# Kernel optimization log

Measured on AMD Instinct MI355X. Metric: run time of the kernel, lower is better.

## Reference

```python
import jax, jax.numpy as jnp
from jax import lax
import numpy as np

D_MODEL = 1024
BATCH = 8
SEQ = 2048
DEPTH = 4
DEC_BATCH = 128
DEC_SEQ = 4

A_HEADS = 4
A_DK = D_MODEL // A_HEADS
A_DV = D_MODEL // A_HEADS
A_WIDTH = A_HEADS * A_DV
A_CHUNK = 128
B_WIDTH = D_MODEL
B_GROUPS = 4
B_CHUNK = 128
C_WIDTH = D_MODEL
C_BLOCKS = 8
C_BLK = C_WIDTH // C_BLOCKS
CONV_W = 4
LRU_C = 8.0
N_BRANCH = 3
ALPHA = float((2 * DEPTH) ** 0.25)
BETA = float((8 * DEPTH) ** -0.25)
LN_EPS = 1e-5
IN_WIDTH = 5 * A_WIDTH + 2 * A_HEADS + 3 * B_WIDTH + 2 * C_WIDTH + N_BRANCH * D_MODEL
F_OFF = 5 * A_WIDTH + A_HEADS


def _split_points():
    sizes = (A_WIDTH,) * 5 + (A_HEADS,) * 2 + (B_WIDTH,) * 3 + (C_WIDTH,) * 2 + (D_MODEL,) * N_BRANCH
    return [int(s) for s in np.cumsum(sizes)[:-1]]


def layer_norm(x, g, b):
    xf = x.astype(jnp.float32)
    mu = xf.mean(-1, keepdims=True)
    var = jnp.mean(jnp.square(xf - mu), -1, keepdims=True)
    return ((xf - mu) * lax.rsqrt(var + LN_EPS) * g.astype(jnp.float32) + b.astype(jnp.float32)).astype(x.dtype)


def head_norm(h, g):
    mu = h.mean(-1, keepdims=True)
    var = jnp.mean(jnp.square(h - mu), -1, keepdims=True)
    y = (h - mu) * lax.rsqrt(var + LN_EPS) * g.reshape(A_HEADS, A_DV).astype(jnp.float32)
    return y.reshape(h.shape[0], h.shape[1], A_WIDTH)


def mlstm_chunk(carry, inp):
    c0, n0, m0 = carry
    q, k, v, it, lf = inp
    L = q.shape[2]
    b = jnp.cumsum(lf, axis=-1)
    g = it - b
    m = b + jnp.maximum(m0[..., None], lax.cummax(g, axis=2))
    causal = jnp.tril(jnp.ones((L, L), dtype=bool))
    logd = b[..., :, None] + g[..., None, :] - m[..., :, None]
    dmat = jnp.exp(jnp.where(causal, logd, -jnp.inf))
    s = jnp.einsum('bhtd,bhsd->bhts', q, k) * dmat
    inter = jnp.exp(b + m0[..., None] - m)
    num = inter[..., None] * jnp.einsum('bhtd,bhde->bhte', q, c0) + jnp.einsum('bhts,bhse->bhte', s, v)
    den = inter * jnp.einsum('bhtd,bhd->bht', q, n0) + s.sum(-1)
    h = num / jnp.maximum(jnp.abs(den), jnp.exp(-m))[..., None]
    m_new = m[..., -1]
    w = jnp.exp(b[..., -1:] + g - m_new[..., None])
    decay = jnp.exp(b[..., -1] + m0 - m_new)
    c_new = decay[..., None, None] * c0 + jnp.einsum('bhs,bhsd,bhse->bhde', w, k, v)
    n_new = decay[..., None] * n0 + jnp.einsum('bhs,bhsd->bhd', w, k)
    return (c_new, n_new, m_new), h


def mlstm_seq(q, k, v, it, lf, c0, n0, m0):
    bsz, T = q.shape[0], q.shape[1]
    L = min(A_CHUNK, T)
    nch = T // L

    def to_chunks(a):
        a = jnp.swapaxes(a, 1, 2)
        a = a.reshape(a.shape[:2] + (nch, L) + a.shape[3:])
        return jnp.moveaxis(a, 2, 0)

    (c, n, m), h = lax.scan(mlstm_chunk, (c0, n0, m0),
                            (to_chunks(q), to_chunks(k), to_chunks(v), to_chunks(it), to_chunks(lf)))
    h = jnp.moveaxis(h, 0, 2).reshape(bsz, A_HEADS, T, A_DV)
    return jnp.swapaxes(h, 1, 2), c, n, m


def chunk_spatial_gate(u, v, ws, bs):
    bsz, T, _ = v.shape
    Tp = -(-T // B_CHUNK) * B_CHUNK
    vp = jnp.pad(v, ((0, 0), (0, Tp - T), (0, 0)))
    vc = vp.reshape(bsz, Tp // B_CHUNK, B_CHUNK, B_GROUPS, B_WIDTH // B_GROUPS)
    wm = ws * jnp.tril(jnp.ones((B_CHUNK, B_CHUNK), ws.dtype))
    mixed = jnp.einsum('gts,bnsgc->bntgc', wm, vc) + bs.T[None, None, :, :, None]
    mixed = mixed.reshape(bsz, Tp, B_WIDTH)[:, :T]
    return u * mixed


def causal_conv(x, buf, w, b):
    T = x.shape[1]
    xp = jnp.concatenate([buf.astype(x.dtype), x], axis=1)
    y = b + w[0] * xp[:, 0:T]
    for j in range(1, CONV_W):
        y = y + w[j] * xp[:, j:j + T]
    return y, xp[:, -(CONV_W - 1):]


def rg_lru(x, h0, wa, ba, wx, bx, lam, reset_first):
    bsz, T, _ = x.shape
    xf = x.astype(jnp.float32)
    xb = xf.reshape(bsz, T, C_BLOCKS, C_BLK)
    r = jax.nn.sigmoid(jnp.einsum('btni,nij->btnj', xb, wa.astype(jnp.float32)).reshape(bsz, T, C_WIDTH) + ba)
    i = jax.nn.sigmoid(jnp.einsum('btni,nij->btnj', xb, wx.astype(jnp.float32)).reshape(bsz, T, C_WIDTH) + bx)
    log_a = LRU_C * r * jax.nn.log_sigmoid(lam.astype(jnp.float32))
    a = jnp.exp(log_a)
    mult = jnp.sqrt(-jnp.expm1(2.0 * log_a))
    if reset_first:
        mult = mult.at[:, 0].set(1.0)
    bterm = mult * i * xf
    if h0 is not None:
        bterm = bterm.at[:, 0].add(a[:, 0] * h0.astype(jnp.float32))

    def combine(lhs, rhs):
        a1, b1 = lhs
        a2, b2 = rhs
        return a1 * a2, a2 * b1 + b2

    _, h = lax.associative_scan(combine, (a, bterm), axis=1)
    return h, h[:, -1]


def mixer_layer(x, p, c0, n0, m0, conv_buf, h0, reset_first):
    bsz, T, _ = x.shape
    proj = jnp.einsum('btd,de->bte', x, p['w_in']) + p['b_in']
    (q, k, v_a, o_a, z_a, i_pre, f_pre, u_b, v_b, z_b, x_c, z_c,
     g_a, g_b, g_c) = jnp.split(proj, _split_points(), axis=-1)
    f32 = jnp.float32
    qh = q.astype(f32).reshape(bsz, T, A_HEADS, A_DK)
    kh = k.astype(f32).reshape(bsz, T, A_HEADS, A_DK) * (A_DK ** -0.5)
    vh = v_a.astype(f32).reshape(bsz, T, A_HEADS, A_DV)
    it = i_pre.astype(f32)
    lf = jax.nn.log_sigmoid(f_pre.astype(f32))
    h_a, c_new, n_new, m_new = mlstm_seq(qh, kh, vh, it, lf, c0, n0, m0)
    h_a = jax.nn.sigmoid(o_a.astype(f32)).reshape(bsz, T, A_HEADS, A_DV) * h_a
    y_a = (head_norm(h_a, p['mlstm_norm_g']) * jax.nn.silu(z_a.astype(f32))).astype(x.dtype)
    vn = layer_norm(v_b, p['gmlp_ln_g'], p['gmlp_ln_b'])
    y_b = chunk_spatial_gate(u_b, vn, p['gmlp_ws'], p['gmlp_bs']) * jax.nn.silu(z_b)
    xc, conv_new = causal_conv(x_c, conv_buf, p['lru_conv_w'], p['lru_conv_b'])
    h_c, h_last = rg_lru(xc, h0, p['lru_wa'], p['lru_ba'], p['lru_wx'], p['lru_bx'], p['lru_lambda'], reset_first)
    y_c = (h_c * jax.nn.silu(z_c.astype(f32))).astype(x.dtype)
    merged = (jax.nn.sigmoid(g_a) * (y_a @ p['w_proj_a'])
              + jax.nn.sigmoid(g_b) * (y_b @ p['w_proj_b'])
              + jax.nn.sigmoid(g_c) * (y_c @ p['w_proj_c']))
    out = merged @ p['w_out']
    x_new = layer_norm(ALPHA * x + out, p['ln_g'], p['ln_b'])
    return x_new, c_new, n_new, m_new, conv_new, h_last, vn


def setup_inputs(seed: int = 0) -> dict:
    key = jax.random.key(seed)
    ks = jax.random.split(key, 32)
    f32 = jnp.float32
    nrm = lambda k, shape, s: jax.random.normal(k, shape, f32) * s
    b_in = nrm(ks[8], (DEPTH, IN_WIDTH), 0.01)
    f_bias = jnp.linspace(3.0, 6.0, A_HEADS, dtype=f32)[None, :] + nrm(ks[9], (DEPTH, A_HEADS), 0.01)
    b_in = b_in.at[:, F_OFF:F_OFF + A_HEADS].set(f_bias)
    u = jax.random.uniform(ks[10], (DEPTH, C_WIDTH), f32, 0.9, 0.999)
    s = u ** (1.0 / LRU_C)
    lam = jnp.log(s) - jnp.log1p(-s)
    return {
        'x_prompt': nrm(ks[0], (BATCH, SEQ, D_MODEL), 1.0),
        'x_sample': nrm(ks[1], (DEC_BATCH, DEC_SEQ, D_MODEL), 1.0),
        'state_mlstm_c': nrm(ks[2], (DEPTH, DEC_BATCH, A_HEADS, A_DK, A_DV), 0.1),
        'state_mlstm_n': nrm(ks[3], (DEPTH, DEC_BATCH, A_HEADS, A_DK), 0.5),
        'state_mlstm_m': nrm(ks[4], (DEPTH, DEC_BATCH, A_HEADS), 1.0),
        'state_lru_conv': nrm(ks[5], (DEPTH, DEC_BATCH, CONV_W - 1, C_WIDTH), 1.0),
        'state_lru_h': nrm(ks[6], (DEPTH, DEC_BATCH, C_WIDTH), 0.5),
        'w_in': nrm(ks[7], (DEPTH, D_MODEL, IN_WIDTH), D_MODEL ** -0.5),
        'b_in': b_in,
        'mlstm_norm_g': 1.0 + nrm(ks[11], (DEPTH, A_WIDTH), 0.01),
        'gmlp_ln_g': 1.0 + nrm(ks[12], (DEPTH, B_WIDTH), 0.01),
        'gmlp_ln_b': nrm(ks[13], (DEPTH, B_WIDTH), 0.01),
        'gmlp_ws': nrm(ks[14], (DEPTH, B_GROUPS, B_CHUNK, B_CHUNK), 0.5 * B_CHUNK ** -0.5),
        'gmlp_bs': 1.0 + nrm(ks[15], (DEPTH, B_GROUPS, B_CHUNK), 0.01),
        'lru_conv_w': nrm(ks[16], (DEPTH, CONV_W, C_WIDTH), CONV_W ** -0.5),
        'lru_conv_b': nrm(ks[17], (DEPTH, C_WIDTH), 0.01),
        'lru_wa': nrm(ks[18], (DEPTH, C_BLOCKS, C_BLK, C_BLK), C_BLK ** -0.5),
        'lru_ba': nrm(ks[19], (DEPTH, C_WIDTH), 0.01),
        'lru_wx': nrm(ks[20], (DEPTH, C_BLOCKS, C_BLK, C_BLK), C_BLK ** -0.5),
        'lru_bx': nrm(ks[21], (DEPTH, C_WIDTH), 0.01),
        'lru_lambda': lam,
        'w_proj_a': nrm(ks[22], (DEPTH, A_WIDTH, D_MODEL), BETA * A_WIDTH ** -0.5),
        'w_proj_b': nrm(ks[23], (DEPTH, B_WIDTH, D_MODEL), BETA * B_WIDTH ** -0.5),
        'w_proj_c': nrm(ks[24], (DEPTH, C_WIDTH, D_MODEL), BETA * C_WIDTH ** -0.5),
        'w_out': nrm(ks[25], (DEPTH, D_MODEL, D_MODEL), BETA * D_MODEL ** -0.5),
        'ln_g': 1.0 + nrm(ks[26], (DEPTH, D_MODEL), 0.01),
        'ln_b': nrm(ks[27], (DEPTH, D_MODEL), 0.01),
    }


def reference(x_prompt, x_sample, state_mlstm_c, state_mlstm_n, state_mlstm_m, state_lru_conv, state_lru_h,
              w_in, b_in, mlstm_norm_g, gmlp_ln_g, gmlp_ln_b, gmlp_ws, gmlp_bs, lru_conv_w, lru_conv_b,
              lru_wa, lru_ba, lru_wx, lru_bx, lru_lambda, w_proj_a, w_proj_b, w_proj_c, w_out, ln_g, ln_b):
    f32 = jnp.float32
    bp = x_prompt.shape[0]
    xp, xs = x_prompt, x_sample
    cp_l, np_l, mp_l, convp_l, hp_l = [], [], [], [], []
    cs_l, ns_l, ms_l, convs_l, hs_l, vs_l = [], [], [], [], [], []
    for l in range(DEPTH):
        p = {'w_in': w_in[l], 'b_in': b_in[l], 'mlstm_norm_g': mlstm_norm_g[l],
             'gmlp_ln_g': gmlp_ln_g[l], 'gmlp_ln_b': gmlp_ln_b[l], 'gmlp_ws': gmlp_ws[l], 'gmlp_bs': gmlp_bs[l],
             'lru_conv_w': lru_conv_w[l], 'lru_conv_b': lru_conv_b[l], 'lru_wa': lru_wa[l], 'lru_ba': lru_ba[l],
             'lru_wx': lru_wx[l], 'lru_bx': lru_bx[l], 'lru_lambda': lru_lambda[l],
             'w_proj_a': w_proj_a[l], 'w_proj_b': w_proj_b[l], 'w_proj_c': w_proj_c[l],
             'w_out': w_out[l], 'ln_g': ln_g[l], 'ln_b': ln_b[l]}
        xp, c, n, m, conv, h, _ = mixer_layer(
            xp, p,
            jnp.zeros((bp, A_HEADS, A_DK, A_DV), f32), jnp.zeros((bp, A_HEADS, A_DK), f32),
            jnp.zeros((bp, A_HEADS), f32), jnp.zeros((bp, CONV_W - 1, C_WIDTH), xp.dtype), None, True)
        cp_l.append(c); np_l.append(n); mp_l.append(m); convp_l.append(conv); hp_l.append(h)
        xs, c, n, m, conv, h, vn = mixer_layer(
            xs, p,
            state_mlstm_c[l].astype(f32), state_mlstm_n[l].astype(f32), state_mlstm_m[l].astype(f32),
            state_lru_conv[l], state_lru_h[l], False)
# ... rest of the reference not shown
```

## Files before the change

### kernel.hip

```cpp
#include <hip/hip_runtime.h>
#include <hip/hip_cooperative_groups.h>
#include <cstdio>
#include <cstdint>
namespace cg = cooperative_groups;

typedef unsigned short bf16_t;
typedef short bf16x8 __attribute__((ext_vector_type(8)));
typedef short s16x4 __attribute__((ext_vector_type(4)));
typedef float f32x4 __attribute__((ext_vector_type(4)));
#define LDSP(T) __attribute__((address_space(3))) T*

constexpr int D = 1024, NPR = 16384, NSM = 512, MT = 16896, NL = 4, SEQ = 2048;
constexpr int INW = 13320, NPJ = 13312;
constexpr int C_Q = 0, C_K = 1024, C_V = 2048, C_O = 3072, C_ZA = 4096, C_UB = 5120, C_VB = 6144, C_ZB = 7168,
              C_XC = 8192, C_ZC = 9216, C_GA = 10240;
constexpr float ALPHA = 1.6817928305074292f;
constexpr float EPS = 1e-5f;
constexpr int LDS_TOTAL = 150 * 1024;
#ifndef DUP_PHASE
#define DUP_PHASE -1
#endif
#define GSYNC xcd_barrier(xb)
#define REP(k) for (int rep_ = 0; rep_ < ((DUP_PHASE == (k)) ? 2 : 1); ++rep_)

// ... 31 lines not shown
constexpr size_t O_MS = O_NS + (size_t)NL * 128 * 4 * 256;
constexpr size_t O_CONVS = O_MS + (size_t)NL * 128 * 4;
constexpr size_t O_HS = O_CONVS + (size_t)NL * 128 * 3 * 1024;
constexpr size_t O_VS = O_HS + (size_t)NL * 128 * 1024;
constexpr size_t O_END = O_VS + (size_t)NL * 128 * 4 * 1024;

enum { I_XP = 0, I_XS, I_SC, I_SN, I_SM, I_SCONV, I_SH, I_WIN, I_BIN, I_NORMG, I_GLNG, I_GLNB, I_GWS, I_GBS, I_CONVW,
       I_CONVB, I_WA, I_BA, I_WX, I_BX, I_LAM, I_WPA, I_WPB, I_WPC, I_WOUT, I_LNG, I_LNB };

struct Params {
  const float* in[27];
  float* out;
  char* ws;
};

__device__ __forceinline__ bf16_t f2bf(float f) {
  unsigned u = __float_as_uint(f);
  u += 0x7fffu + ((u >> 16) & 1u);
  return (bf16_t)(u >> 16);
}
__device__ __forceinline__ float bf2f(bf16_t h) { return __uint_as_float(((unsigned)h) << 16); }
__device__ __forceinline__ unsigned pk2(float a, float b) {
  unsigned r;
  asm("v_cvt_pk_bf16_f32 %0, %1, %2" : "=v"(r) : "v"(a), "v"(b));
  return r;
}
__device__ __forceinline__ float bflo(unsigned u) { return __uint_as_float(u << 16); }
__device__ __forceinline__ float bfhi(unsigned u) { return __uint_as_float(u & 0xffff0000u); }
__device__ __forceinline__ float sigm(float x) { return __builtin_amdgcn_rcpf(1.f + __expf(-x)); }
__device__ __forceinline__ float silu(float x) { return x * sigm(x); }
__device__ __forceinline__ float logsig(float x) { return fminf(x, 0.f) - log1pf(__expf(-fabsf(x))); }
__device__ __forceinline__ float shf(float v, int src) {
  return __int_as_float(__builtin_amdgcn_ds_bpermute(src << 2, __float_as_int(v)));
}
#define SHX(v, o) shf((v), lane ^ (o))
#define SHU(v, o) shf((v), (lane >= (o)) ? lane - (o) : lane)
__device__ __forceinline__ float wave_sum_l(float v, int lane) {
#pragma unroll
  for (int o = 1; o < 64; o <<= 1) v += shf(v, lane ^ o);
  return v;
}
#define wave_sum(v) wave_sum_l((v), lane)
__device__ __forceinline__ f32x4 mfma16(bf16x8 a, bf16x8 b, f32x4 c) {
  return __builtin_amdgcn_mfma_f32_16x16x32_bf16(a, b, c, 0, 0, 0);
}
__device__ __forceinline__ bf16x8 frag_t(const bf16_t* T, int stride, int r0, int k0, int lane) {
  const int fr = lane & 15, fq = lane >> 4;
  const bf16_t* q = T + (k0 + fq * 8 + (fr >> 2)) * stride + r0 + (fr & 3) * 4;
  s16x4 a = __builtin_amdgcn_ds_read_tr16_b64_v4i16((LDSP(s16x4))q);
  s16x4 b = __builtin_amdgcn_ds_read_tr16_b64_v4i16((LDSP(s16x4))(q + 4 * stride));
  bf16x8 r = {a[0], a[1], a[2], a[3], b[0], b[1], b[2], b[3]};
  return r;
}
__device__ __forceinline__ void unpack8(uint4 v, float* f) {
  f[0] = bflo(v.x); f[1] = bfhi(v.x); f[2] = bflo(v.y); f[3] = bfhi(v.y);
  f[4] = bflo(v.z); f[5] = bfhi(v.z); f[6] = bflo(v.w); f[7] = bfhi(v.w);
}
__device__ __forceinline__ uint4 pack8(const float* f) {
  uint4 o; o.x = pk2(f[0], f[1]); o.y = pk2(f[2], f[3]); o.z = pk2(f[4], f[5]); o.w = pk2(f[6], f[7]);
  return o;
}

__device__ __forceinline__ int otid() { int t = threadIdx.x; asm volatile("" : "+v"(t)); return t; }

__device__ __forceinline__ void tconv_item(const float* src, int lds_, bf16_t* dst, int ldd, int k0, int n0s, int n0d,
                                           float* scr, int lane) {
#pragma unroll 8
  for (int i = 0; i < 32; ++i) {
    const int kk = 2 * i + (lane >> 5);
    scr[kk * 33 + (lane & 31)] = src[(size_t)(k0 + kk) * lds_ + n0s + (lane & 31)];
  }
  const int c = lane & 7;
#pragma unroll
  for (int j = 0; j < 4; ++j) {
    const int n = (lane >> 3) + 8 * j;
    const float* t = scr + (8 * c) * 33 + n;
    uint4 o;
    o.x = pk2(t[0 * 33], t[1 * 33]); o.y = pk2(t[2 * 33], t[3 * 33]);
    o.z = pk2(t[4 * 33], t[5 * 33]); o.w = pk2(t[6 * 33], t[7 * 33]);
    *(uint4*)(dst + (size_t)(n0d + n) * ldd + k0 + 8 * c) = o;
  }
}

__device__ __forceinline__ void phase_convert(const Params& p, char* smem, int l_lo, int l_hi) {
  const int tid = otid(), lane = tid & 63, wid = tid >> 6;
  float* scr = (float*)smem + wid * (64 * 33);
  constexpr int N_IN = NL * 16 * 416, N_PJ = NL * 4 * 16 * 32, N_LR = NL * 2 * 8 * 8;
  for (int it = blockIdx.x * 8 + wid; it < N_IN + N_PJ + N_LR; it += gridDim.x * 8) {
    int r = it;
    if (r < N_IN) {
      int l = r / (16 * 416), q = r % (16 * 416), kt = q / 416, nt = q % 416;
      if (l < l_lo || l >= l_hi) continue;
      int n0d = nt * 32, n0s = n0d + (n0d >= 5120 ? 8 : 0);
      tconv_item(p.in[I_WIN] + (size_t)l * D * INW, INW, (bf16_t*)(p.ws + W_WTIN) + (size_t)l * NPJ * D, D, kt * 64, n0s,
                 n0d, scr, lane);
      continue;
    }
    r -= N_IN;
    if (r < N_PJ) {
      int lm = r >> 9, q = r & 511, kt = q >> 5, nt = q & 31, l = lm >> 2, mat = lm & 3;
      if (l < l_lo || l >= l_hi) continue;
      const float* src = p.in[I_WPA + mat] + (size_t)l * D * D;
      tconv_item(src, D, (bf16_t*)(p.ws + W_WTP) + (size_t)lm * D * D, D, kt * 64, nt * 32, nt * 32, scr, lane);
      continue;
    }
    r -= N_PJ;
    {
      int q = r & 7, lmn = r >> 3, n = lmn & 7, mat = (lmn >> 3) & 1, l = lmn >> 4;
      if (l < l_lo || l >= l_hi) continue;
      const float* src = p.in[mat ? I_WX : I_WA] + (size_t)(l * 8 + n) * 16384;
      tconv_item(src, 128, (bf16_t*)(p.ws + W_WTL) + (size_t)((l * 2 + mat) * 8 + n) * 16384, 128, (q >> 2) * 64,
                 (q & 3) * 32, (q & 3) * 32, scr, lane);
    }
  }
  __syncthreads();
  if (l_lo != 0) return;
  bf16_t* wm = (bf16_t*)(p.ws + W_WM);
  const float* gws = p.in[I_GWS];
  for (int idx = blockIdx.x * 512 + otid(); idx < NL * 4 * 128 * 128; idx += gridDim.x * 512) {
    int t = (idx >> 7) & 127, s = idx & 127;
    wm[idx] = f2bf(s <= t ? gws[idx] : 0.f);
  }
}

__device__ __forceinline__ void row_pass(const Params& p, int l, char* smem) {
  const int tid = otid(), lane = tid & 63, wid = tid >> 6;
  float* sWg = (float*)smem;
  if (l < NL) {
    const float* w = p.in[I_WIN] + (size_t)l * D * INW;
    for (int idx = tid; idx < 8192; idx += 512) {
      int j = idx >> 10, k = idx & 1023;
      sWg[idx] = w[(size_t)k * INW + 5120 + j];
    }
  }
  __syncthreads();
  bf16_t* XB = (bf16_t*)(p.ws + W_XB);
  float* XF = (float*)(p.ws + W_XF);
  const float* PRE = (const float*)(p.ws + W_PRE);
  float* GATE = (float*)(p.ws + W_GATE);
  for (int r = blockIdx.x * 8 + wid; r < MT; r += gridDim.x * 8) {
    float4 v[4];
    if (l == 0) {
      const float* src = r < NPR ? p.in[I_XP] + (size_t)r * D : p.in[I_XS] + (size_t)(r - NPR) * D;
#pragma unroll
      for (int i = 0; i < 4; ++i) v[i] = ((const float4*)src)[lane + 64 * i];
    } else {
      const float* src = PRE + (size_t)r * D;
      float s = 0.f;
#pragma unroll
      for (int i = 0; i < 4; ++i) { v[i] = ((const float4*)src)[lane + 64 * i]; s += (v[i].x + v[i].y) + (v[i].z + v[i].w); }
      const float mean = wave_sum(s) * (1.f / D);
      float s2 = 0.f;
#pragma unroll
      for (int i = 0; i < 4; ++i) {
        v[i].x -= mean; v[i].y -= mean; v[i].z -= mean; v[i].w -= mean;
        s2 += (v[i].x * v[i].x + v[i].y * v[i].y) + (v[i].z * v[i].z + v[i].w * v[i].w);
      }
      const float rstd = rsqrtf(wave_sum(s2) * (1.f / D) + EPS);
      const float4* g4 = (const float4*)(p.in[I_LNG] + (size_t)(l - 1) * D);
      const float4* b4 = (const float4*)(p.in[I_LNB] + (size_t)(l - 1) * D);
      float* dst = (l == NL) ? p.out + O_Y + (size_t)r * D : XF + (size_t)r * D;
#pragma unroll
      for (int i = 0; i < 4; ++i) {
        float4 g = g4[lane + 64 * i], b = b4[lane + 64 * i];
        v[i].x = v[i].x * rstd * g.x + b.x; v[i].y = v[i].y * rstd * g.y + b.y;
        v[i].z = v[i].z * rstd * g.z + b.z; v[i].w = v[i].w * rstd * g.w + b.w;
        ((float4*)dst)[lane + 64 * i] = v[i];
      }
    }
    if (l < NL) {
#pragma unroll
      for (int i = 0; i < 4; ++i) {
        uint2 o; o.x = pk2(v[i].x, v[i].y); o.y = pk2(v[i].z, v[i].w);
        ((uint2*)(XB + (size_t)r * D))[lane + 64 * i] = o;
      }
      float ga[8];
#pragma unroll
      for (int j = 0; j < 8; ++j) {
        float a = 0.f;
#pragma unroll
        for (int i = 0; i < 4; ++i) {
          float4 w = ((const float4*)(sWg + j * 1024))[lane + 64 * i];
          a += v[i].x * w.x + v[i].y * w.y + v[i].z * w.z + v[i].w * w.w;
        }
        ga[j] = wave_sum(a);
      }
      if (lane == 0) {
        const float* bi = p.in[I_BIN] + (size_t)l * INW + 5120;
        float4 o0 = {ga[0] + bi[0], ga[1] + bi[1], ga[2] + bi[2], ga[3] + bi[3]};
        float4 o1 = {ga[4] + bi[4], ga[5] + bi[5], ga[6] + bi[6], ga[7] + bi[7]};
        ((float4*)(GATE + (size_t)r * 8))[0] = o0;
        ((float4*)(GATE + (size_t)r * 8))[1] = o1;
      }
    }
  }
  __syncthreads();
}

constexpr int KD = 1024, BK = 64, HALF = 128, HTB = HALF * BK * 2;
// ... 255 lines not shown
      const int swz = ((srow & 3) << 1) | (srow & 8);
#pragma unroll
      for (int n2 = 0; n2 < 8; ++n2) {
        const int ch = ((wc * 128 + n2 * 16) >> 3) + ((fr & 3) >> 1);
        const char* va = sV + srow * 512 + ((ch ^ swz) << 4) + (fr & 1) * 8;
        s16x4 a = __builtin_amdgcn_ds_read_tr16_b64_v4i16((LDSP(s16x4))va);
        s16x4 bq = __builtin_amdgcn_ds_read_tr16_b64_v4i16((LDSP(s16x4))(va + 4 * 512));
        bf16x8 vf = {a[0], a[1], a[2], a[3], bq[0], bq[1], bq[2], bq[3]};
        oacc[0][n2] = mfma16(vf, pf0, oacc[0][n2]);
        oacc[1][n2] = mfma16(vf, pf1, oacc[1][n2]);
      }
    }
  }
  __syncthreads();
#undef FL_ISSUE
  float dn[2];
#pragma unroll
  for (int m = 0; m < 2; ++m) {
    float v = den[m];
    v += SHX(v, 16); v += SHX(v, 32);
    if (fq == 0) sRed[wc * 128 + wr * 32 + m * 16 + fr] = v;
  }
  __syncthreads();
#pragma unroll
  for (int m = 0; m < 2; ++m) {
    const int tl = wr * 32 + m * 16 + fr;
    float d = sRed[tl] + sRed[128 + tl];
    dn[m] = 1.f / fmaxf(fabsf(d), EM[qi * 128 + tl]);
  }
  float s1[2] = {0.f, 0.f}, s2[2] = {0.f, 0.f};
#pragma unroll
  for (int m = 0; m < 2; ++m) {
    const size_t row = rowbase + qi * 128 + wr * 32 + m * 16 + fr;
#pragma unroll
    for (int n2 = 0; n2 < 8; ++n2) {
      const int col = h * 256 + wc * 128 + n2 * 16 + fq * 4;
      const uint2 ov = *(const uint2*)(P + row * NPJ + C_O + col);
      const float o[4] = {bflo(ov.x), bfhi(ov.x), bflo(ov.y), bfhi(ov.y)};
#pragma unroll
      for (int r = 0; r < 4; ++r) {
        float hv = oacc[m][n2][r] * dn[m] * sigm(o[r]);
        oacc[m][n2][r] = hv;
        s1[m] += hv; s2[m] += hv * hv;
      }
    }
  }
#pragma unroll
  for (int m = 0; m < 2; ++m) {
    float a = s1[m], q = s2[m];
    a += SHX(a, 16); a += SHX(a, 32);
    q += SHX(q, 16); q += SHX(q, 32);
    if (fq == 0) { sRed[256 + wc * 128 + wr * 32 + m * 16 + fr] = a; sRed[512 + wc * 128 + wr * 32 + m * 16 + fr] = q; }
  }
  __syncthreads();
  bf16_t* Y0 = (bf16_t*)(p.ws + W_Y);
  const float* ng = p.in[I_NORMG] + (size_t)l * D;
#pragma unroll
  for (int m = 0; m < 2; ++m) {
    const int tl = wr * 32 + m * 16 + fr;
    const float mean = (sRed[256 + tl] + sRed[256 + 128 + tl]) * (1.f / 256.f);
    const float var = (sRed[512 + tl] + sRed[512 + 128 + tl]) * (1.f / 256.f) - mean * mean;
    const float rstd = rsqrtf(fmaxf(var, 0.f) + EPS);
    const size_t row = rowbase + qi * 128 + tl;
#pragma unroll
    for (int n2 = 0; n2 < 8; ++n2) {
      const int col = h * 256 + wc * 128 + n2 * 16 + fq * 4;
      const uint2 zv = *(const uint2*)(P + row * NPJ + C_ZA + col);
      const float4 g4 = *(const float4*)(ng + col);
      const float z[4] = {bflo(zv.x), bfhi(zv.x), bflo(zv.y), bfhi(zv.y)};
      const float gg[4] = {g4.x, g4.y, g4.z, g4.w};
      float y[4];
#pragma unroll
      for (int r = 0; r < 4; ++r) y[r] = (oacc[m][n2][r] - mean) * rstd * gg[r] * silu(z[r]);
      uint2 o; o.x = pk2(y[0], y[1]); o.y = pk2(y[2], y[3]);
      *(uint2*)(Y0 + row * D + col) = o;
    }
  }
  __syncthreads();
}

__device__ __forceinline__ void mlstm_final(const Params& p, int l, int bh, int dq, char* smem) {
  const int tid = otid(), lane = tid & 63, wid = tid >> 6, fr = lane & 15, fq = lane >> 4, wr = wid >> 2, wc = wid & 3;
  const int b = bh >> 2, h = bh & 3;
  bf16_t* sKw = (bf16_t*)smem;
  bf16_t* sV = (bf16_t*)(smem + 18432);
  float* sW = (float*)(smem + 18432 + 69632);
  const bf16_t* P = (const bf16_t*)(p.ws + W_P);
  const float* G = (const float*)(p.ws + W_G) + (size_t)bh * SEQ;
  const float mxl = ((const float*)(p.ws + W_MX))[(size_t)bh * SEQ + SEQ - 1];
  const size_t rowbase = (size_t)b * SEQ;
  f32x4 acc[2][4];
#pragma unroll
  for (int m = 0; m < 2; ++m)
#pragma unroll
    for (int n = 0; n < 4; ++n) acc[m][n] = f32x4{0.f, 0.f, 0.f, 0.f};
  float nacc = 0.f;
#pragma unroll 1
  for (int ch = 0; ch < 16; ++ch) {
    if (tid < 128) sW[tid] = __expf(G[ch * 128 + tid] - mxl) * 0.0625f;
    __syncthreads();
#pragma unroll
    for (int i = 0; i < 2; ++i) {
      int c = tid + 512 * i, r = c >> 3, c8 = c & 7;
      uint4 kv = *(const uint4*)(P + (rowbase + ch * 128 + r) * NPJ + C_K + h * 256 + dq * 64 + c8 * 8);
      float f[8]; unpack8(kv, f);
      const float w = sW[r];
#pragma unroll
      for (int e = 0; e < 8; ++e) f[e] *= w;
      *(uint4*)(sKw + r * 72 + c8 * 8) = pack8(f);
    }
#pragma unroll
    for (int i = 0; i < 8; ++i) {
      int c = tid + 512 * i, r = c >> 5, c8 = c & 31;
      *(uint4*)(sV + r * 272 + c8 * 8) = *(const uint4*)(P + (rowbase + ch * 128 + r) * NPJ + C_V + h * 256 + c8 * 8);
    }
    __syncthreads();
#pragma unroll
    for (int kk = 0; kk < 4; ++kk) {
      bf16x8 kf0 = frag_t(sKw, 72, wr * 32, kk * 32, lane);
      bf16x8 kf1 = frag_t(sKw, 72, wr * 32 + 16, kk * 32, lane);
#pragma unroll
      for (int n = 0; n < 4; ++n) {
        bf16x8 vf = frag_t(sV, 272, wc * 64 + n * 16, kk * 32, lane);
        acc[0][n] = mfma16(vf, kf0, acc[0][n]);
        acc[1][n] = mfma16(vf, kf1, acc[1][n]);
      }
    }
    {
      float a = 0.f;
#pragma unroll
      for (int s = 0; s < 16; ++s) a += bf2f(sKw[(wid * 16 + s) * 72 + lane]);
      nacc += a;
    }
    __syncthreads();
  }
  float* oc = p.out + O_CP + ((size_t)l * 32 + bh) * 65536;
#pragma unroll
  for (int m = 0; m < 2; ++m)
#pragma unroll
    for (int n = 0; n < 4; ++n) {
      const int d = dq * 64 + wr * 32 + m * 16 + fr, e = wc * 64 + n * 16 + fq * 4;
      *(float4*)(oc + (size_t)d * 256 + e) = float4{acc[m][n][0], acc[m][n][1], acc[m][n][2], acc[m][n][3]};
    }
  sW[tid] = nacc;
  __syncthreads();
  if (tid < 64) {
    float a = 0.f;
#pragma unroll
    for (int w8 = 0; w8 < 8; ++w8) a += sW[w8 * 64 + tid];
    p.out[O_NP + ((size_t)l * 32 + bh) * 256 + dq * 64 + tid] = a;
  }
  __syncthreads();
}

__device__ __forceinline__ void mlstm_sample(const Params& p, int l, int b, int h, char* smem) {
  const int tid = otid(), lane = tid & 63, wid = tid >> 6;
  float* sq = (float*)smem;
  float* sk = sq + 1024;
  float* sv = sk + 1024;
  float* sn0 = sv + 1024;
  float* sqk = sn0 + 256;
  float* ssc = sqk + 32;
  float* sst = ssc + 32;
  float* snum = sst + 32;
  const bf16_t* P = (const bf16_t*)(p.ws + W_P);
  const float* GATE = (const float*)(p.ws + W_GATE);
  const size_t R0 = (size_t)NPR + b * 4;
  const size_t sidx = ((size_t)l * 128 + b) * 4 + h;
#pragma unroll
  for (int i = 0; i < 6; ++i) {
    int idx = tid + 512 * i, which = idx >> 10, t = (idx >> 8) & 3, d = idx & 255;
    sq[idx] = bf2f(P[(R0 + t) * NPJ + which * 1024 + h * 256 + d]);
  }
  if (tid < 256) sn0[tid] = p.in[I_SN][sidx * 256 + tid];
  const float m0 = p.in[I_SM][sidx];
  float g[4], cm[4], mm[4];
  {
    float bc = 0.f, run = m0;
#pragma unroll
    for (int t = 0; t < 4; ++t) {
      float itv = GATE[(R0 + t) * 8 + h];
      bc += logsig(GATE[(R0 + t) * 8 + 4 + h]);
      g[t] = itv - bc;
      run = fmaxf(run, g[t]);
      cm[t] = run;
      mm[t] = bc + run;
    }
  }
  __syncthreads();
  {
    const int pp = tid >> 5, li = tid & 31, t = pp >> 2, s = pp & 3;
    float part = 0.f;
#pragma unroll
    for (int d8 = 0; d8 < 8; ++d8) part += sq[t * 256 + li * 8 + d8] * sk[s * 256 + li * 8 + d8];
#pragma unroll
    for (int o = 16; o >= 1; o >>= 1) part += SHX(part, o);
    if (li == 0) sqk[pp] = part * 0.0625f;
    float part2 = 0.f;
    const int t2 = pp & 3;
#pragma unroll
    for (int d8 = 0; d8 < 8; ++d8) part2 += sq[t2 * 256 + li * 8 + d8] * sn0[li * 8 + d8];
#pragma unroll
    for (int o = 16; o >= 1; o >>= 1) part2 += SHX(part2, o);
    if (li == 0 && pp < 4) sqk[16 + pp] = part2;
  }
  __syncthreads();
  float w[4];
#pragma unroll
  for (int s = 0; s < 4; ++s) w[s] = __expf(g[s] - cm[3]) * 0.0625f;
  const float decay = __expf(m0 - cm[3]);
  if (tid == 0) {
#pragma unroll
    for (int t = 0; t < 4; ++t) {
      const float inter = __expf(m0 - cm[t]);
      float dsum = inter * sqk[16 + t];
#pragma unroll
      for (int s = 0; s < 4; ++s) {
        float st = (s <= t) ? sqk[t * 4 + s] * __expf(g[s] - cm[t]) : 0.f;
// ... 483 lines not shown
}
__device__ __forceinline__ void dep_wait(unsigned* ctr, unsigned target) {
  if (threadIdx.x == 0) {
    unsigned sp = 0;
    while (__hip_atomic_load(ctr, __ATOMIC_RELAXED, __HIP_MEMORY_SCOPE_AGENT) < target) {
      __builtin_amdgcn_s_sleep(2);
      if (++sp > (1u << 24)) break;
    }
    __builtin_amdgcn_fence(__ATOMIC_ACQUIRE, "agent");
    asm volatile("s_waitcnt vmcnt(0)" ::: "memory");
  }
  __syncthreads();
}

#define XB_TMO 128
#define XB_XCNT(j) (256 + 64 * (j))
#define XB_XSUB(j) (1280 + 64 * (j))
#define XB_XGEN(j) (2304 + 64 * (j))
#define XB_TOP 3328
#define XB_TOPGEN 3392
#define XCD_BAR_WORDS 3456
#define XB_SPIN_CAP (1u << 22)
__device__ __forceinline__ unsigned xb_ld(unsigned* p) { return __hip_atomic_load(p, __ATOMIC_RELAXED, __HIP_MEMORY_SCOPE_AGENT); }
__device__ __forceinline__ unsigned xb_add(unsigned* p, unsigned v) { return __hip_atomic_fetch_add(p, v, __ATOMIC_RELAXED, __HIP_MEMORY_SCOPE_AGENT); }
__device__ __forceinline__ unsigned xb_xcc_id() { return (unsigned)__builtin_amdgcn_s_getreg((3 << 11) | 20) & 0xFu; }
#define XB_SPIN(cond, bar) do { unsigned _sp = 0; while (cond) { __builtin_amdgcn_s_sleep(1); \
    if ((++_sp & 255u) == 0u) { if (xb_ld(&(bar)[XB_TMO])) break; if (_sp > XB_SPIN_CAP) { atomicAdd(&(bar)[XB_TMO], 1u); break; } } } } while (0)
struct XcdBarrier { unsigned* bar; unsigned x; volatile LDSP(unsigned) st; };
__device__ __forceinline__ XcdBarrier xcd_barrier_post(unsigned* bar, volatile LDSP(unsigned) st) {
  XcdBarrier b; b.bar = bar; b.x = xb_xcc_id(); b.st = st;
  if (threadIdx.x == 0) (void)xb_add(&bar[XB_XCNT(b.x)], 1u);
  return b;
}
__device__ __forceinline__ void xcd_barrier_complete(unsigned* bar, unsigned x, unsigned& nloc, unsigned& nx) {
  const unsigned G = gridDim.x * gridDim.y * gridDim.z;
  unsigned sum, cnt, mine, sp = 0u;
  for (;;) {
    sum = 0u; cnt = 0u; mine = 0u;
#pragma unroll
    for (unsigned j = 0; j < 16; ++j) { const unsigned c = xb_ld(&bar[XB_XCNT(j)]); sum += c; cnt += (c > 0u) ? 1u : 0u; mine = (j == x) ? c : mine; }
    if (sum == G) break;
    __builtin_amdgcn_s_sleep(1);
    if ((++sp & 255u) == 0u) { if (xb_ld(&bar[XB_TMO])) break; if (sp > XB_SPIN_CAP) { atomicAdd(&bar[XB_TMO], 1u); break; } }
  }
  nloc = mine > 0u ? mine : 1u; nx = cnt > 0u ? cnt : 1u;
}
__device__ __forceinline__ void xcd_barrier(const XcdBarrier& b) {
  asm volatile("s_waitcnt vmcnt(0)" ::: "memory");
  __syncthreads();
  if (threadIdx.x == 0) {
    unsigned* bar = b.bar;
    __builtin_amdgcn_s_waitcnt(0);
    unsigned nloc = b.st[0], nx = b.st[1];
    if (nloc == 0u) { xcd_barrier_complete(bar, b.x, nloc, nx); b.st[0] = nloc; b.st[1] = nx; }
    const unsigned old = xb_add(&bar[XB_XSUB(b.x)], 1u);
    const unsigned gen = old / nloc;
    if (old + 1u == (gen + 1u) * nloc) {
      __builtin_amdgcn_fence(__ATOMIC_RELEASE, "agent");
      asm volatile("s_waitcnt vmcnt(0)" ::: "memory");
      const unsigned og = xb_add(&bar[XB_TOP], 1u);
      const unsigned tg = og / nx;
      if (og + 1u == (tg + 1u) * nx) xb_add(&bar[XB_TOPGEN], 1u);
      else XB_SPIN(xb_ld(&bar[XB_TOPGEN]) == tg, bar);
      __builtin_amdgcn_fence(__ATOMIC_ACQUIRE, "agent");
      xb_add(&bar[XB_XGEN(b.x)], 1u);
      asm volatile("s_waitcnt vmcnt(0)" ::: "memory");
    } else {
      XB_SPIN(xb_ld(&bar[XB_XGEN(b.x)]) == gen, bar);
      __builtin_amdgcn_fence(__ATOMIC_ACQUIRE, "agent");
      asm volatile("s_waitcnt vmcnt(0)" ::: "memory");
    }
  }
  __syncthreads();
}

__global__ void __launch_bounds__(512) mega(Params p) {
  extern __shared__ __attribute__((aligned(16))) char smem[];
  cg::grid_group grid = cg::this_grid();
  const int G = gridDim.x, bid = blockIdx.x;
  volatile LDSP(unsigned) xst = (volatile LDSP(unsigned))(smem + LDS_TOTAL - 16);
  if (threadIdx.x == 0) { xst[0] = 0u; xst[1] = 0u; xst[2] = 0u; xst[3] = 0u; }
  __syncthreads();
  XcdBarrier xb = xcd_barrier_post((unsigned*)(p.ws + W_BAR), xst);
  phase_convert(p, smem, 0, 1);
  row_pass(p, 0, smem);
  grid.sync();
#pragma unroll 1
  for (int l = 0; l < NL; ++l) {
    for (int it = bid; it < 32; it += G) mlstm_scalars(p, l, it, smem);
    REP(0) {
      const bf16_t* A = (const bf16_t*)(p.ws + W_XB);
      const bf16_t* Bt = (const bf16_t*)(p.ws + W_WTIN) + (size_t)l * NPJ * D;
      const float* bias = p.in[I_BIN] + (size_t)l * INW;
      bf16_t* const P = (bf16_t*)(p.ws + W_P);
      bool primed = false;
#pragma unroll 1
      for (int L = bid; L < 66 * 52; L += G) {
        int pm, pn; tile_map(L, 66, 52, pm, pn, 4);
        f32x4 acc[2][2][4][2];
        gemm_tile(A, Bt, pm * 256, pn * 256, smem, acc, primed);
        EPI_IDX
        float4 bvv[2][2];
#pragma unroll
        for (int bj = 0; bj < 2; ++bj)
#pragma unroll
          for (int n = 0; n < 2; ++n) {
            const int col = pn * 256 + bj * 128 + wc * 32 + n * 16 + fq * 4;
            bvv[bj][n] = *(const float4*)(bias + col + (col >= 5120 ? 8 : 0));
          }
        asm volatile("s_waitcnt vmcnt(0)" ::: "memory");
        primed = (L + G < 66 * 52);
        if (primed) { int pm2, pn2; tile_map(L + G, 66, 52, pm2, pn2, 4); gemm_tile(A, Bt, pm2 * 256, pn2 * 256, smem, acc, false, true); }
        EPI_LOOP {
          const int row = pm * 256 + ai * 128 + wr * 64 + m * 16 + fr, col = pn * 256 + bj * 128 + wc * 32 + n * 16 + fq * 4;
          const float4 bv = bvv[bj][n];
          uint2 o;
          o.x = pk2(acc[ai][bj][m][n][0] + bv.x, acc[ai][bj][m][n][1] + bv.y);
          o.y = pk2(acc[ai][bj][m][n][2] + bv.z, acc[ai][bj][m][n][3] + bv.w);
          *(uint2*)(P + (size_t)row * NPJ + col) = o;
        }
      }
    }
    GSYNC;
    {
      constexpr int Q_S = 656, Q_X4 = Q_S + 8, Q_F1 = Q_X4 + 256, Q_X5 = Q_F1 + 8, Q_FN = Q_X5 + 128, Q_F2 = Q_FN + 128, Q_LR = Q_F2 + 512,
                    Q_F3 = Q_LR + 128, Q_G2 = Q_F3 + 512;
      unsigned* qbase = (unsigned*)(p.ws + W_QCT) + l * 64;
      volatile LDSP(int) qslot = (volatile LDSP(int))(smem + LDS_TOTAL - 32);
      if (threadIdx.x == 0) qslot[0] = (int)xb_add(qbase, 1u);
      __syncthreads();
      int it = qslot[0];
#pragma unroll 1
      while (it < Q_G2) {
        __syncthreads();
        int nxt = 0;
        int r = it, fq_ = -1, fbh = 0;
        if (r >= Q_X4 && r < Q_F1) { fq_ = 15 - ((r - Q_X4) >> 5); fbh = (r - Q_X4) & 31; }
        else if (r >= Q_FN && r < Q_F2) { fq_ = 7 - ((r - Q_FN) >> 5); fbh = (r - Q_FN) & 31; }
        else if (r >= Q_LR && r < Q_F3) { fq_ = 3 - ((r - Q_LR) >> 5); fbh = (r - Q_LR) & 31; }
        if (fq_ < 0 && threadIdx.x == 0) nxt = (int)xb_add(qbase, 1u);
        if (fq_ >= 0) { mlstm_flash(p, l, fbh, fq_, smem); if (threadIdx.x == 0) nxt = (int)xb_add(qbase, 1u); }
        else if (r < Q_S) {
          if (r < 512) mlstm_sample(p, l, r >> 2, r & 3, smem);
          else if (r < 640) gmlp_sample(p, l, r - 512, smem);
          else lru_tile(p, l, (r - 640) >> 2, r & 3, true, smem);
          dep_signal(qbase + 16);
        }
        else if (r < Q_X4) { r -= Q_S; dep_wait(qbase + 16, 656u); x4_unit(p, l, 64 + (r >> 2), r & 3, smem); dep_signal(qbase + 32 + 16 * (r >> 2)); }
        else if (r < Q_X5) { r -= Q_F1; dep_wait(qbase + 32 + 16 * (r >> 2), 4u); x5_unit(p, l, 64 + (r >> 2), r & 3, smem); }
        else if (r < Q_FN) { r -= Q_X5; mlstm_final(p, l, r >> 2, r & 3, smem); }
        else if (r < Q_LR) { r -= Q_F2; lru_tile(p, l, r >> 2, r & 3, false, smem); }
        else { r -= Q_F3; gmlp_prompt(p, l, r >> 6, (r >> 2) & 15, r & 3, smem); }
        if (threadIdx.x == 0) qslot[0] = nxt;
        __syncthreads();
        it = qslot[0];
      }
      if (l == 0) phase_convert(p, smem, 1, NL);
    }
    GSYNC;
    for (int it = bid; it < 256; it += G) lru_fix(p, l, it >> 1, it & 1);
    GSYNC;
#pragma unroll 1
    for (int L = bid; L < 64 * 4; L += G) { int pm, pn; tile_map(L, 64, 4, pm, pn); x4_unit(p, l, pm, pn, smem); }
    GSYNC;
#pragma unroll 1
    for (int L = bid; L < 64 * 4; L += G) { int pm, pn; tile_map(L, 64, 4, pm, pn); x5_unit(p, l, pm, pn, smem); }
    GSYNC;
    row_pass(p, l + 1, smem);
    GSYNC;
  }
}

extern "C" void kernel_launch(void* const* d_in, const int* in_sizes, int n_in, void* d_out, int out_size, void* d_ws,
                              size_t ws_size, hipStream_t stream) {
  constexpr size_t kLds = LDS_TOTAL;
  static int grid_blocks = 0;
  if (!grid_blocks) {
    int dev = 0, cus = 0, per_cu = 0;
    (void)hipGetDevice(&dev);
    (void)hipDeviceGetAttribute(&cus, hipDeviceAttributeMultiprocessorCount, dev);
    (void)hipFuncSetAttribute((const void*)mega, hipFuncAttributeMaxDynamicSharedMemorySize, (int)kLds);
    (void)hipOccupancyMaxActiveBlocksPerMultiprocessor(&per_cu, (const void*)mega, 512, kLds);
    if (per_cu < 1) per_cu = 1;
    grid_blocks = cus * per_cu;
    if (grid_blocks % 8) grid_blocks -= grid_blocks % 8;
    if (ws_size < W_END || n_in != 27 || (size_t)out_size != O_END)
      fprintf(stderr, "kernel_launch: unexpected sizes ws %zu (need %zu) n_in %d out %d (expect %zu)\n", ws_size,
              (size_t)W_END, n_in, out_size, (size_t)O_END);
  }
  (void)hipMemsetAsync((char*)d_ws + W_BAR, 0, W_CTL_END - W_BAR, stream);
  Params p{};
  for (int i = 0; i < 27; ++i) p.in[i] = (const float*)d_in[i];
  p.out = (float*)d_out;
  p.ws = (char*)d_ws;
  void* args[] = {&p};
  hipError_t e = hipLaunchCooperativeKernel((const void*)mega, dim3(grid_blocks), dim3(512), args, kLds, stream);
  if (e != hipSuccess) fprintf(stderr, "cooperative launch failed: %s (grid %d)\n", hipGetErrorString(e), grid_blocks);
}
```

Before: 5.501 ms.

## Split mixer work queue into per-XCD mLSTM flash queues and phased counters

Replaces the single interleaved atomic work queue with three phases: sample/x4 work, then mLSTM flash chunks drawn from per-XCD queues (each XCD handling 4 of the 32 batch-heads so its K/V stay in that XCD's L2), then remaining final/LRU/gMLP/x5 work. This also moves all weight conversion for every layer into the prologue instead of overlapping layers 1-3 conversion with the layer-0 queue. It aims at better L2 locality for flash chunks. The cost is that the flash work can no longer fill gaps among other work, there are extra barriers between phases, and the prologue becomes longer.

```diff
diff --git a/kernel.hip b/kernel.hip
--- a/kernel.hip
+++ b/kernel.hip
@@ -137,7 +137,7 @@
   }
 }
 
-__device__ __forceinline__ void phase_convert(const Params& p, char* smem, int l_lo, int l_hi) {
+__device__ __forceinline__ void phase_convert(const Params& p, char* smem) {
   const int tid = otid(), lane = tid & 63, wid = tid >> 6;
   float* scr = (float*)smem + wid * (64 * 33);
   constexpr int N_IN = NL * 16 * 416, N_PJ = NL * 4 * 16 * 32, N_LR = NL * 2 * 8 * 8;
@@ -145,7 +145,6 @@
     int r = it;
     if (r < N_IN) {
       int l = r / (16 * 416), q = r % (16 * 416), kt = q / 416, nt = q % 416;
-      if (l < l_lo || l >= l_hi) continue;
       int n0d = nt * 32, n0s = n0d + (n0d >= 5120 ? 8 : 0);
       tconv_item(p.in[I_WIN] + (size_t)l * D * INW, INW, (bf16_t*)(p.ws + W_WTIN) + (size_t)l * NPJ * D, D, kt * 64, n0s,
                  n0d, scr, lane);
@@ -154,7 +153,6 @@
     r -= N_IN;
     if (r < N_PJ) {
       int lm = r >> 9, q = r & 511, kt = q >> 5, nt = q & 31, l = lm >> 2, mat = lm & 3;
-      if (l < l_lo || l >= l_hi) continue;
       const float* src = p.in[I_WPA + mat] + (size_t)l * D * D;
       tconv_item(src, D, (bf16_t*)(p.ws + W_WTP) + (size_t)lm * D * D, D, kt * 64, nt * 32, nt * 32, scr, lane);
       continue;
@@ -162,14 +160,12 @@
     r -= N_PJ;
     {
       int q = r & 7, lmn = r >> 3, n = lmn & 7, mat = (lmn >> 3) & 1, l = lmn >> 4;
-      if (l < l_lo || l >= l_hi) continue;
       const float* src = p.in[mat ? I_WX : I_WA] + (size_t)(l * 8 + n) * 16384;
       tconv_item(src, 128, (bf16_t*)(p.ws + W_WTL) + (size_t)((l * 2 + mat) * 8 + n) * 16384, 128, (q >> 2) * 64,
                  (q & 3) * 32, (q & 3) * 32, scr, lane);
     }
   }
   __syncthreads();
-  if (l_lo != 0) return;
   bf16_t* wm = (bf16_t*)(p.ws + W_WM);
   const float* gws = p.in[I_GWS];
   for (int idx = blockIdx.x * 512 + otid(); idx < NL * 4 * 128 * 128; idx += gridDim.x * 512) {
@@ -1292,7 +1288,7 @@
   if (threadIdx.x == 0) { xst[0] = 0u; xst[1] = 0u; xst[2] = 0u; xst[3] = 0u; }
   __syncthreads();
   XcdBarrier xb = xcd_barrier_post((unsigned*)(p.ws + W_BAR), xst);
-  phase_convert(p, smem, 0, 1);
+  phase_convert(p, smem);
   row_pass(p, 0, smem);
   grid.sync();
 #pragma unroll 1
@@ -1333,39 +1329,64 @@
     }
     GSYNC;
     {
-      constexpr int Q_S = 656, Q_X4 = Q_S + 8, Q_F1 = Q_X4 + 256, Q_X5 = Q_F1 + 8, Q_FN = Q_X5 + 128, Q_F2 = Q_FN + 128, Q_LR = Q_F2 + 512,
-                    Q_F3 = Q_LR + 128, Q_G2 = Q_F3 + 512;
       unsigned* qbase = (unsigned*)(p.ws + W_QCT) + l * 64;
       volatile LDSP(int) qslot = (volatile LDSP(int))(smem + LDS_TOTAL - 32);
+      const int xq = (int)(xb.x & 7u);
+      int it;
       if (threadIdx.x == 0) qslot[0] = (int)xb_add(qbase, 1u);
       __syncthreads();
-      int it = qslot[0];
+      it = qslot[0];
 #pragma unroll 1
-      while (it < Q_G2) {
+      while (it < 664) {
         __syncthreads();
         int nxt = 0;
-        int r = it, fq_ = -1, fbh = 0;
-        if (r >= Q_X4 && r < Q_F1) { fq_ = 15 - ((r - Q_X4) >> 5); fbh = (r - Q_X4) & 31; }
-        else if (r >= Q_FN && r < Q_F2) { fq_ = 7 - ((r - Q_FN) >> 5); fbh = (r - Q_FN) & 31; }
-        else if (r >= Q_LR && r < Q_F3) { fq_ = 3 - ((r - Q_LR) >> 5); fbh = (r - Q_LR) & 31; }
-        if (fq_ < 0 && threadIdx.x == 0) nxt = (int)xb_add(qbase, 1u);
-        if (fq_ >= 0) { mlstm_flash(p, l, fbh, fq_, smem); if (threadIdx.x == 0) nxt = (int)xb_add(qbase, 1u); }
-        else if (r < Q_S) {
+        if (threadIdx.x == 0) nxt = (int)xb_add(qbase, 1u);
+        int r = it;
+        if (r < 656) {
           if (r < 512) mlstm_sample(p, l, r >> 2, r & 3, smem);
           else if (r < 640) gmlp_sample(p, l, r - 512, smem);
           else lru_tile(p, l, (r - 640) >> 2, r & 3, true, smem);
           dep_signal(qbase + 16);
+        } else {
+          r -= 656;
+          dep_wait(qbase + 16, 656u);
+          x4_unit(p, l, 64 + (r >> 2), r & 3, smem);
+          dep_signal(qbase + 32 + 16 * (r >> 2));
         }
-        else if (r < Q_X4) { r -= Q_S; dep_wait(qbase + 16, 656u); x4_unit(p, l, 64 + (r >> 2), r & 3, smem); dep_signal(qbase + 32 + 16 * (r >> 2)); }
-        else if (r < Q_X5) { r -= Q_F1; dep_wait(qbase + 32 + 16 * (r >> 2), 4u); x5_unit(p, l, 64 + (r >> 2), r & 3, smem); }
-        else if (r < Q_FN) { r -= Q_X5; mlstm_final(p, l, r >> 2, r & 3, smem); }
-        else if (r < Q_LR) { r -= Q_F2; lru_tile(p, l, r >> 2, r & 3, false, smem); }
-        else { r -= Q_F3; gmlp_prompt(p, l, r >> 6, (r >> 2) & 15, r & 3, smem); }
         if (threadIdx.x == 0) qslot[0] = nxt;
         __syncthreads();
         it = qslot[0];
       }
-      if (l == 0) phase_convert(p, smem, 1, NL);
+      __syncthreads();
+      if (threadIdx.x == 0) qslot[0] = (int)xb_add(qbase + 4 + xq, 1u);
+      __syncthreads();
+      it = qslot[0];
+#pragma unroll 1
+      while (it < 64) {
+        __syncthreads();
+        mlstm_flash(p, l, 4 * xq + (it & 3), 15 - (it >> 2), smem);
+        if (threadIdx.x == 0) qslot[0] = (int)xb_add(qbase + 4 + xq, 1u);
+        __syncthreads();
+        it = qslot[0];
+      }
+      __syncthreads();
+      if (threadIdx.x == 0) qslot[0] = (int)xb_add(qbase + 2, 1u);
+      __syncthreads();
+      it = qslot[0];
+#pragma unroll 1
+      while (it < 1160) {
+        __syncthreads();
+        int nxt = 0;
+        if (threadIdx.x == 0) nxt = (int)xb_add(qbase + 2, 1u);
+        int r = it;
+        if (r < 8) { dep_wait(qbase + 32 + 16 * (r >> 2), 4u); x5_unit(p, l, 64 + (r >> 2), r & 3, smem); }
+        else if (r < 136) { r -= 8; mlstm_final(p, l, r >> 2, r & 3, smem); }
+        else if (r < 648) { r -= 136; lru_tile(p, l, r >> 2, r & 3, false, smem); }
+        else { r -= 648; gmlp_prompt(p, l, r >> 6, (r >> 2) & 15, r & 3, smem); }
+        if (threadIdx.x == 0) qslot[0] = nxt;
+        __syncthreads();
+        it = qslot[0];
+      }
     }
     GSYNC;
     for (int it = bid; it < 256; it += G) lru_fix(p, l, it >> 1, it & 1);
```

Measured after the change: 5.429 ms. Within noise of the previous version (-1.3%).

## Pipeline mlstm_final with async LDS triple buffering and convert all weights upfront

Applied to the files above, without the earlier changes.

mlstm_final now stages K and V tiles through a three-deep ring filled by global_load_lds DMA into XOR-swizzled LDS, in 64-row steps. Operands are read with transposing ds_read_tr16 loads, and the decay weights are applied in registers while building MFMA fragments. All stabiliser weights are precomputed once into LDS, which removes the per-chunk exp and the register-staged copy. Separately, weight conversion for every layer is moved back to kernel start instead of being overlapped with the layer-0 work queue, which may lengthen the prologue.

```diff
diff --git a/kernel.hip b/kernel.hip
--- a/kernel.hip
+++ b/kernel.hip
@@ -137,7 +137,7 @@
   }
 }
 
-__device__ __forceinline__ void phase_convert(const Params& p, char* smem, int l_lo, int l_hi) {
+__device__ __forceinline__ void phase_convert(const Params& p, char* smem) {
   const int tid = otid(), lane = tid & 63, wid = tid >> 6;
   float* scr = (float*)smem + wid * (64 * 33);
   constexpr int N_IN = NL * 16 * 416, N_PJ = NL * 4 * 16 * 32, N_LR = NL * 2 * 8 * 8;
@@ -145,7 +145,6 @@
     int r = it;
     if (r < N_IN) {
       int l = r / (16 * 416), q = r % (16 * 416), kt = q / 416, nt = q % 416;
-      if (l < l_lo || l >= l_hi) continue;
       int n0d = nt * 32, n0s = n0d + (n0d >= 5120 ? 8 : 0);
       tconv_item(p.in[I_WIN] + (size_t)l * D * INW, INW, (bf16_t*)(p.ws + W_WTIN) + (size_t)l * NPJ * D, D, kt * 64, n0s,
                  n0d, scr, lane);
@@ -154,7 +153,6 @@
     r -= N_IN;
     if (r < N_PJ) {
       int lm = r >> 9, q = r & 511, kt = q >> 5, nt = q & 31, l = lm >> 2, mat = lm & 3;
-      if (l < l_lo || l >= l_hi) continue;
       const float* src = p.in[I_WPA + mat] + (size_t)l * D * D;
       tconv_item(src, D, (bf16_t*)(p.ws + W_WTP) + (size_t)lm * D * D, D, kt * 64, nt * 32, nt * 32, scr, lane);
       continue;
@@ -162,14 +160,12 @@
     r -= N_PJ;
     {
       int q = r & 7, lmn = r >> 3, n = lmn & 7, mat = (lmn >> 3) & 1, l = lmn >> 4;
-      if (l < l_lo || l >= l_hi) continue;
       const float* src = p.in[mat ? I_WX : I_WA] + (size_t)(l * 8 + n) * 16384;
       tconv_item(src, 128, (bf16_t*)(p.ws + W_WTL) + (size_t)((l * 2 + mat) * 8 + n) * 16384, 128, (q >> 2) * 64,
                  (q & 3) * 32, (q & 3) * 32, scr, lane);
     }
   }
   __syncthreads();
-  if (l_lo != 0) return;
   bf16_t* wm = (bf16_t*)(p.ws + W_WM);
   const float* gws = p.in[I_GWS];
   for (int idx = blockIdx.x * 512 + otid(); idx < NL * 4 * 128 * 128; idx += gridDim.x * 512) {
@@ -591,13 +587,39 @@
 __device__ __forceinline__ void mlstm_final(const Params& p, int l, int bh, int dq, char* smem) {
   const int tid = otid(), lane = tid & 63, wid = tid >> 6, fr = lane & 15, fq = lane >> 4, wr = wid >> 2, wc = wid & 3;
   const int b = bh >> 2, h = bh & 3;
-  bf16_t* sKw = (bf16_t*)smem;
-  bf16_t* sV = (bf16_t*)(smem + 18432);
-  float* sW = (float*)(smem + 18432 + 69632);
+  char* sVb = smem;
+  char* sKb = smem + 98304;
+  float* sWall = (float*)(smem + 122880);
+  float* sW = (float*)(smem + 131072);
   const bf16_t* P = (const bf16_t*)(p.ws + W_P);
   const float* G = (const float*)(p.ws + W_G) + (size_t)bh * SEQ;
   const float mxl = ((const float*)(p.ws + W_MX))[(size_t)bh * SEQ + SEQ - 1];
   const size_t rowbase = (size_t)b * SEQ;
+  {
+    const float4 g4 = ((const float4*)G)[tid];
+    float4 w4 = {__expf(g4.x - mxl) * 0.0625f, __expf(g4.y - mxl) * 0.0625f, __expf(g4.z - mxl) * 0.0625f, __expf(g4.w - mxl) * 0.0625f};
+    ((float4*)sWall)[tid] = w4;
+  }
+#define FN_ISSUE(jb)                                                                                                  \
+  do {                                                                                                                \
+    const int buf_ = (jb) % 3;                                                                                        \
+    const bf16_t* rp0_ = P + (rowbase + (size_t)(jb) * 64) * NPJ + h * 256;                                           \
+    _Pragma("unroll") for (int i_ = 0; i_ < 4; ++i_) {                                                                \
+      const int r_ = (wid * 4 + i_) * 2 + (lane >> 5), cs_ = lane & 31;                                               \
+      const int cv_ = cs_ ^ (((r_ & 3) << 1) | (r_ & 8));                                                             \
+      __builtin_amdgcn_global_load_lds((const unsigned*)(rp0_ + (size_t)r_ * NPJ + C_V + cv_ * 8),                    \
+                                       (unsigned*)(sVb + buf_ * 32768 + (wid * 4 + i_) * 1024 + lane * 16), 16, 0, 0); \
+    }                                                                                                                 \
+    {                                                                                                                 \
+      const int r_ = wid * 8 + (lane >> 3), cs_ = lane & 7;                                                           \
+      const int ck_ = cs_ ^ ((r_ & 3) << 1);                                                                          \
+      __builtin_amdgcn_global_load_lds((const unsigned*)(rp0_ + (size_t)r_ * NPJ + C_K + dq * 64 + ck_ * 8),          \
+                                       (unsigned*)(sKb + buf_ * 8192 + wid * 1024 + lane * 16), 16, 0, 0);            \
+    }                                                                                                                 \
+  } while (0)
+  asm volatile("s_waitcnt vmcnt(0)" ::: "memory");
+  FN_ISSUE(0);
+  FN_ISSUE(1);
   f32x4 acc[2][4];
 #pragma unroll
   for (int m = 0; m < 2; ++m)
@@ -605,44 +627,57 @@
     for (int n = 0; n < 4; ++n) acc[m][n] = f32x4{0.f, 0.f, 0.f, 0.f};
   float nacc = 0.f;
 #pragma unroll 1
-  for (int ch = 0; ch < 16; ++ch) {
-    if (tid < 128) sW[tid] = __expf(G[ch * 128 + tid] - mxl) * 0.0625f;
+  for (int j = 0; j < 32; ++j) {
+    if (j + 1 < 32) asm volatile("s_waitcnt vmcnt(5)" ::: "memory");
+    else asm volatile("s_waitcnt vmcnt(0)" ::: "memory");
     __syncthreads();
-#pragma unroll
-    for (int i = 0; i < 2; ++i) {
-      int c = tid + 512 * i, r = c >> 3, c8 = c & 7;
-      uint4 kv = *(const uint4*)(P + (rowbase + ch * 128 + r) * NPJ + C_K + h * 256 + dq * 64 + c8 * 8);
-      float f[8]; unpack8(kv, f);
-      const float w = sW[r];
-#pragma unroll
-      for (int e = 0; e < 8; ++e) f[e] *= w;
-      *(uint4*)(sKw + r * 72 + c8 * 8) = pack8(f);
-    }
-#pragma unroll
-    for (int i = 0; i < 8; ++i) {
-      int c = tid + 512 * i, r = c >> 5, c8 = c & 31;
-      *(uint4*)(sV + r * 272 + c8 * 8) = *(const uint4*)(P + (rowbase + ch * 128 + r) * NPJ + C_V + h * 256 + c8 * 8);
-    }
-    __syncthreads();
-#pragma unroll
-    for (int kk = 0; kk < 4; ++kk) {
-      bf16x8 kf0 = frag_t(sKw, 72, wr * 32, kk * 32, lane);
-      bf16x8 kf1 = frag_t(sKw, 72, wr * 32 + 16, kk * 32, lane);
+    if (j + 2 < 32) FN_ISSUE(j + 2);
+    const char* sV = sVb + (j % 3) * 32768;
+    const char* sK = sKb + (j % 3) * 8192;
+#pragma unroll
+    for (int kk = 0; kk < 2; ++kk) {
+      const int srow = kk * 32 + fq * 8 + (fr >> 2);
+      const float4 wa = *(const float4*)(sWall + j * 64 + kk * 32 + fq * 8);
+      const float4 wb = *(const float4*)(sWall + j * 64 + kk * 32 + fq * 8 + 4);
+      bf16x8 kf[2];
+#pragma unroll
+      for (int m = 0; m < 2; ++m) {
+        const int d0 = wr * 32 + m * 16 + (fr & 3) * 4;
+        const char* ka = sK + srow * 128 + ((((d0 >> 3) ^ ((srow & 3) << 1)) & 7) << 4) + ((d0 >> 2) & 1) * 8;
+        s16x4 a = __builtin_amdgcn_ds_read_tr16_b64_v4i16((LDSP(s16x4))ka);
+        s16x4 bq = __builtin_amdgcn_ds_read_tr16_b64_v4i16((LDSP(s16x4))(ka + 4 * 128));
+        const unsigned u0 = pk2(bf2f((bf16_t)a[0]) * wa.x, bf2f((bf16_t)a[1]) * wa.y);
+        const unsigned u1 = pk2(bf2f((bf16_t)a[2]) * wa.z, bf2f((bf16_t)a[3]) * wa.w);
+        const unsigned u2 = pk2(bf2f((bf16_t)bq[0]) * wb.x, bf2f((bf16_t)bq[1]) * wb.y);
+        const unsigned u3 = pk2(bf2f((bf16_t)bq[2]) * wb.z, bf2f((bf16_t)bq[3]) * wb.w);
+        kf[m] = bf16x8{(short)(u0 & 0xffff), (short)(u0 >> 16), (short)(u1 & 0xffff), (short)(u1 >> 16),
+                       (short)(u2 & 0xffff), (short)(u2 >> 16), (short)(u3 & 0xffff), (short)(u3 >> 16)};
+      }
+      const int swz = ((srow & 3) << 1) | (srow & 8);
 #pragma unroll
       for (int n = 0; n < 4; ++n) {
-        bf16x8 vf = frag_t(sV, 272, wc * 64 + n * 16, kk * 32, lane);
-        acc[0][n] = mfma16(vf, kf0, acc[0][n]);
-        acc[1][n] = mfma16(vf, kf1, acc[1][n]);
+        const int ch = ((wc * 64 + n * 16) >> 3) + ((fr & 3) >> 1);
+        const char* va = sV + srow * 512 + ((ch ^ swz) << 4) + (fr & 1) * 8;
+        s16x4 a = __builtin_amdgcn_ds_read_tr16_b64_v4i16((LDSP(s16x4))va);
+        s16x4 bq = __builtin_amdgcn_ds_read_tr16_b64_v4i16((LDSP(s16x4))(va + 4 * 512));
+        bf16x8 vf = {a[0], a[1], a[2], a[3], bq[0], bq[1], bq[2], bq[3]};
+        acc[0][n] = mfma16(vf, kf[0], acc[0][n]);
+        acc[1][n] = mfma16(vf, kf[1], acc[1][n]);
       }
     }
     {
       float a = 0.f;
 #pragma unroll
-      for (int s = 0; s < 16; ++s) a += bf2f(sKw[(wid * 16 + s) * 72 + lane]);
+      for (int s8 = 0; s8 < 8; ++s8) {
+        const int srow = wid * 8 + s8;
+        const bf16_t kv = *(const bf16_t*)(sK + srow * 128 + ((((lane >> 3) ^ ((srow & 3) << 1)) & 7) << 4) + (lane & 7) * 2);
+        a += bf2f(kv) * sWall[j * 64 + srow];
+      }
       nacc += a;
     }
-    __syncthreads();
-  }
+  }
+  __syncthreads();
+#undef FN_ISSUE
   float* oc = p.out + O_CP + ((size_t)l * 32 + bh) * 65536;
 #pragma unroll
   for (int m = 0; m < 2; ++m)
@@ -1292,7 +1327,7 @@
   if (threadIdx.x == 0) { xst[0] = 0u; xst[1] = 0u; xst[2] = 0u; xst[3] = 0u; }
   __syncthreads();
   XcdBarrier xb = xcd_barrier_post((unsigned*)(p.ws + W_BAR), xst);
-  phase_convert(p, smem, 0, 1);
+  phase_convert(p, smem);
   row_pass(p, 0, smem);
   grid.sync();
 #pragma unroll 1
@@ -1365,7 +1400,6 @@
         __syncthreads();
         it = qslot[0];
       }
-      if (l == 0) phase_convert(p, smem, 1, NL);
     }
     GSYNC;
     for (int it = bid; it < 256; it += G) lru_fix(p, l, it >> 1, it & 1);
```

Result: faster. 5.372 ms (-2.3%).
